# Kernel optimization log

Measured on AMD Instinct MI355X. Metric: run time of the kernel, lower is better.

## Reference

```python
"""Hybrid bidirectional encoder block: parallel multi-scale pooling mixer and bidirectional RWKV-7 time mixer
merged by per-channel sigmoid gates, then a squared-ReLU MLP, then a final RMSNorm.

Inputs:  x_prompt (BATCH, SEQ, D_MODEL), x_sample (DEC_BATCH, DEC_SEQ, D_MODEL), per-layer weights stacked on a leading DEPTH axis.
Outputs: (y_prompt (BATCH, SEQ, D_MODEL), y_sample (DEC_BATCH, DEC_SEQ, D_MODEL)), both computed with the same weights.
"""
import jax, jax.numpy as jnp
from jax import lax
import numpy as np

D_MODEL = 1024
BATCH = 32
SEQ = 2048
DEPTH = 1
DEC_BATCH = 2
DEC_SEQ = 16384

POOL_GROUPS = 4
POOL_GROUP_DIM = 128
POOL_WIDTH = POOL_GROUPS * POOL_GROUP_DIM
POOL_WINDOWS = (2, 4, 8, 16)
HEAD_DIM = 64
N_HEADS = D_MODEL // HEAD_DIM
RWKV_WIDTH = N_HEADS * HEAD_DIM
DECAY_LORA = 64
AAA_LORA = 64
GATE_LORA = 128
D_FF = 4 * D_MODEL
N_BRANCHES = 2
RMS_EPS = 1e-6
GN_EPS = 64e-5
L2_EPS = 1e-12

COL_POOL = 0
COL_R = COL_POOL + POOL_WIDTH
COL_K = COL_R + RWKV_WIDTH
COL_V = COL_K + RWKV_WIDTH
COL_W = COL_V + RWKV_WIDTH
COL_A = COL_W + DECAY_LORA
COL_G = COL_A + AAA_LORA
COL_GATE = COL_G + GATE_LORA
IN_COLS = COL_GATE + N_BRANCHES * D_MODEL
SHIFT_WIDTH = COL_GATE - COL_R


def rms_norm(x, g):
    xf = x.astype(jnp.float32)
    y = xf * lax.rsqrt(jnp.mean(xf * xf, axis=-1, keepdims=True) + RMS_EPS)
    return (y * g.astype(jnp.float32)).astype(x.dtype)


def centred_shift_mix(z, mu_prev, mu_next):
    z_prev = jnp.pad(z, ((0, 0), (1, 0), (0, 0)))[:, :-1]
    z_next = jnp.pad(z, ((0, 0), (0, 1), (0, 0)))[:, 1:]
    return z + mu_prev * (z_prev - z) + mu_next * (z_next - z)


def multiscale_pool(u):
    B, S, _ = u.shape
    ug = u.reshape(B, S, POOL_GROUPS, POOL_GROUP_DIM).astype(jnp.float32)
    cs = jnp.concatenate([jnp.zeros((B, 1, POOL_GROUPS, POOL_GROUP_DIM), jnp.float32),
                          jnp.cumsum(ug, axis=1)], axis=1)
    t = np.arange(S)
    outs = []
    for gi, w in enumerate(POOL_WINDOWS):
        lo = np.maximum(t - w // 2, 0)
        hi = np.minimum(t + w // 2 - 1, S - 1)
        cnt = (hi - lo + 1).astype(np.float32)[None, :, None]
        csg = cs[:, :, gi]
        outs.append((csg[:, hi + 1] - csg[:, lo]) / cnt - ug[:, :, gi])
    return jnp.stack(outs, axis=2)


def wkv7_scan(r, k, v, w, kk, a, reverse):
    B, _, H, N = r.shape
    xs = tuple(jnp.moveaxis(t_, 1, 0) for t_ in (r, k, v, w, -kk, kk * a))

    def step(state, inp):
        r_t, k_t, v_t, w_t, a_t, b_t = inp
        sa = jnp.einsum('bhvk,bhk->bhv', state, a_t)
        state = (state * w_t[:, :, None, :] + sa[..., None] * b_t[:, :, None, :]
                 + v_t[..., None] * k_t[:, :, None, :])
        return state, jnp.einsum('bhvk,bhk->bhv', state, r_t)

    s0 = jnp.zeros((B, H, N, N), jnp.float32)
    _, ys = lax.scan(step, s0, xs, reverse=reverse)
    return jnp.moveaxis(ys, 0, 1)


def head_group_norm(y, w, b):
    mean = jnp.mean(y, axis=-1, keepdims=True)
    var = jnp.mean(jnp.square(y - mean), axis=-1, keepdims=True)
    return ((y - mean) * lax.rsqrt(var + GN_EPS) * w.reshape(N_HEADS, HEAD_DIM).astype(jnp.float32)
            + b.reshape(N_HEADS, HEAD_DIM).astype(jnp.float32))


def rwkv_branch(zr, zk, zv, zw, za, zg, k_k, k_a, r_k, w0_f, w_up_f, a0_f, a_up_f,
                w0_b, w_up_b, a0_b, a_up_b, g_up, ln_w, ln_b):
    B, S, _ = zr.shape
    heads = lambda t_: t_.astype(jnp.float32).reshape(B, S, N_HEADS, HEAD_DIM)
    r, k, v = heads(zr), heads(zk), heads(zv)
    kk = heads(zk * k_k)
    kk = kk / jnp.maximum(jnp.linalg.norm(kk, axis=-1, keepdims=True), L2_EPS)
    k_a_h = k_a.reshape(N_HEADS, HEAD_DIM).astype(jnp.float32)
    tw = jnp.tanh(zw)
    y_sum = jnp.zeros_like(r)
    k_sum = jnp.zeros_like(r)
    for w0, w_up, a0, a_up, rev in ((w0_f, w_up_f, a0_f, a_up_f, False),
                                    (w0_b, w_up_b, a0_b, a_up_b, True)):
        w_raw = (w0 + tw @ w_up).astype(jnp.float32)
        w = jnp.exp(-jnp.exp(-jax.nn.softplus(-w_raw) - 0.5))
        a = heads(jax.nn.sigmoid(a0 + za @ a_up))
        k_d = k * (1.0 + (a - 1.0) * k_a_h)
        y_sum = y_sum + wkv7_scan(r, k_d, v, heads(w), kk, a, rev)
        k_sum = k_sum + k_d
    y = head_group_norm(y_sum, ln_w, ln_b)
    y = y + jnp.sum(r * k_sum * r_k.astype(jnp.float32), axis=-1, keepdims=True) * v
    g = jax.nn.sigmoid(zg) @ g_up
    return (y.reshape(B, S, RWKV_WIDTH) * g.astype(jnp.float32)).astype(zr.dtype)


def encoder_layer(x, g_mix, w_in, b_gate, mu_prev, mu_next, pool_w, pool_scale, w_pool_br,
                  k_k, k_a, r_k, w0_f, w_up_f, a0_f, a_up_f, w0_b, w_up_b, a0_b, a_up_b,
                  g_up, ln_w, ln_b, w_rwkv_br, w_out, g_ffn, w_ff1, w_ff2):
    B, S, _ = x.shape
    xn = rms_norm(x, g_mix)
    z = xn @ w_in
    pooled = multiscale_pool(z[..., COL_POOL:COL_R])
    pooled = jnp.einsum('bsgc,gcd->bsgd', pooled, pool_w.astype(jnp.float32))
    pooled = (pooled.reshape(B, S, POOL_WIDTH) * pool_scale.astype(jnp.float32)).astype(x.dtype)
    pool_out = pooled @ w_pool_br
    zs = centred_shift_mix(z[..., COL_R:COL_GATE], mu_prev, mu_next)
    o = lambda c0, c1: zs[..., c0 - COL_R:c1 - COL_R]
    rw = rwkv_branch(o(COL_R, COL_K), o(COL_K, COL_V), o(COL_V, COL_W), o(COL_W, COL_A),
                     o(COL_A, COL_G), o(COL_G, COL_GATE), k_k, k_a, r_k, w0_f, w_up_f, a0_f, a_up_f,
                     w0_b, w_up_b, a0_b, a_up_b, g_up, ln_w, ln_b)
    rwkv_out = rw @ w_rwkv_br
    gates = jax.nn.sigmoid(z[..., COL_GATE:] + b_gate)
    merged = gates[..., :D_MODEL] * pool_out + gates[..., D_MODEL:] * rwkv_out
    x = x + merged @ w_out
    hn = rms_norm(x, g_ffn)
    return x + jnp.square(jax.nn.relu(hn @ w_ff1)) @ w_ff2


def setup_inputs(seed: int = 0) -> dict:
    key = jax.random.key(seed)
    ks = iter(jax.random.split(key, 40))
    nrm = lambda shape, scale: scale * jax.random.normal(next(ks), shape, jnp.float32)
    uni = lambda shape, lo, hi: jax.random.uniform(next(ks), shape, jnp.float32, lo, hi)
    L = DEPTH
    return {
        "x_prompt": nrm((BATCH, SEQ, D_MODEL), 1.0),
        "x_sample": nrm((DEC_BATCH, DEC_SEQ, D_MODEL), 1.0),
        "g_mix": 1.0 + nrm((L, D_MODEL), 0.05),
        "w_in": nrm((L, D_MODEL, IN_COLS), D_MODEL ** -0.5),
        "b_gate": nrm((L, N_BRANCHES * D_MODEL), 0.1),
        "mu_prev": uni((L, SHIFT_WIDTH), 0.1, 0.5),
        "mu_next": uni((L, SHIFT_WIDTH), 0.1, 0.5),
        "pool_w": nrm((L, POOL_GROUPS, POOL_GROUP_DIM, POOL_GROUP_DIM), POOL_GROUP_DIM ** -0.5),
        "pool_scale": 1.0 + nrm((L, POOL_WIDTH), 0.1),
        "w_pool_br": nrm((L, POOL_WIDTH, D_MODEL), POOL_WIDTH ** -0.5),
        "k_k": 0.85 + nrm((L, RWKV_WIDTH), 0.05),
        "k_a": 1.0 + nrm((L, RWKV_WIDTH), 0.05),
        "r_k": nrm((L, N_HEADS, HEAD_DIM), 0.1),
        "w0_f": uni((L, RWKV_WIDTH), -5.0, 1.0),
        "w_up_f": nrm((L, DECAY_LORA, RWKV_WIDTH), 0.5 * DECAY_LORA ** -0.5),
        "a0_f": nrm((L, RWKV_WIDTH), 0.5),
        "a_up_f": nrm((L, AAA_LORA, RWKV_WIDTH), 0.5 * AAA_LORA ** -0.5),
        "w0_b": uni((L, RWKV_WIDTH), -5.0, 1.0),
        "w_up_b": nrm((L, DECAY_LORA, RWKV_WIDTH), 0.5 * DECAY_LORA ** -0.5),
        "a0_b": nrm((L, RWKV_WIDTH), 0.5),
        "a_up_b": nrm((L, AAA_LORA, RWKV_WIDTH), 0.5 * AAA_LORA ** -0.5),
        "g_up": nrm((L, GATE_LORA, RWKV_WIDTH), GATE_LORA ** -0.5),
        "ln_w": 1.0 + nrm((L, RWKV_WIDTH), 0.05),
        "ln_b": nrm((L, RWKV_WIDTH), 0.02),
        "w_rwkv_br": nrm((L, RWKV_WIDTH, D_MODEL), RWKV_WIDTH ** -0.5),
        "w_out": nrm((L, D_MODEL, D_MODEL), D_MODEL ** -0.5),
        "g_ffn": 1.0 + nrm((L, D_MODEL), 0.05),
        "w_ff1": nrm((L, D_MODEL, D_FF), D_MODEL ** -0.5),
        "w_ff2": nrm((L, D_FF, D_MODEL), D_FF ** -0.5),
        "g_final": 1.0 + nrm((D_MODEL,), 0.05),
    }


def reference(x_prompt, x_sample, g_mix, w_in, b_gate, mu_prev, mu_next, pool_w, pool_scale,
              w_pool_br, k_k, k_a, r_k, w0_f, w_up_f, a0_f, a_up_f, w0_b, w_up_b, a0_b, a_up_b,
              g_up, ln_w, ln_b, w_rwkv_br, w_out, g_ffn, w_ff1, w_ff2, g_final):
    def trunk(x):
        for l in range(DEPTH):
            x = encoder_layer(x, g_mix[l], w_in[l], b_gate[l], mu_prev[l], mu_next[l], pool_w[l],
                              pool_scale[l], w_pool_br[l], k_k[l], k_a[l], r_k[l], w0_f[l], w_up_f[l],
                              a0_f[l], a_up_f[l], w0_b[l], w_up_b[l], a0_b[l], a_up_b[l], g_up[l],
                              ln_w[l], ln_b[l], w_rwkv_br[l], w_out[l], g_ffn[l], w_ff1[l], w_ff2[l])
        return rms_norm(x, g_final)

    y_prompt = trunk(x_prompt)
    y_sample = trunk(x_sample)
    return (y_prompt, y_sample)
```

## Files before the change

kernel.hip:

```cpp
#include <hip/hip_runtime.h>
#include <hip/hip_cooperative_groups.h>
#include <cstdio>
namespace cg = cooperative_groups;

#define LAS __attribute__((address_space(3)))
typedef unsigned short bf16_t;
typedef short bf16x8 __attribute__((ext_vector_type(8)));
typedef float f32x4 __attribute__((ext_vector_type(4)));
typedef float f32x2 __attribute__((ext_vector_type(2)));
typedef unsigned u32x4 __attribute__((ext_vector_type(4)));
typedef unsigned u32x2 __attribute__((ext_vector_type(2)));

constexpr int T_TOK = 98304, DM = 1024, TP = 65536;
constexpr int ZLD = 3840;
constexpr int COL_R = 512, COL_K = 1536, COL_V = 2560, COL_W = 3584, COL_A = 3648, COL_G = 3712;
constexpr size_t MiB = 1ull << 20;
constexpr size_t OFF_WIN = 0, OFF_WEFF = 12 * MiB, OFF_WRBR = 13 * MiB, OFF_WOUT = 15 * MiB, OFF_WFF1 = 17 * MiB, OFF_WFF2 = 25 * MiB, OFF_WG = 33 * MiB;
constexpr size_t OFF_ROWSQ = 34 * MiB, OFF_ROWSQ2 = 34 * MiB + 512 * 1024, OFF_QUEUE = 35 * MiB, OFF_BONUS = 36 * MiB;
constexpr size_t OFF_R1 = 48 * MiB, OFF_Z = 240 * MiB;
constexpr size_t OFF_POOLED = OFF_R1, OFF_SG = OFF_R1 + 96 * MiB, OFF_XN2 = OFF_Z, OFF_GATES = OFF_Z + 192 * MiB, OFF_MERGED = OFF_Z + 576 * MiB;
constexpr size_t OFF_X1B = OFF_R1, OFF_X1 = OFF_Z, OFF_HLO = OFF_Z + 384 * MiB;
constexpr size_t U_BYTES = (size_t)T_TOK * 1024 * 2;

struct Params {
    const float *x_prompt, *x_sample, *g_mix, *w_in, *b_gate, *mu_prev, *mu_next, *pool_w, *pool_scale, *w_pool_br, *k_k, *k_a, *r_k,
        *w0_f, *w_up_f, *a0_f, *a_up_f, *w0_b, *w_up_b, *a0_b, *a_up_b, *g_up, *ln_w, *ln_b, *w_rwkv_br, *w_out, *g_ffn, *w_ff1, *w_ff2, *g_final;
    float* out; unsigned char* ws;
};

__device__ __forceinline__ float bf_lo(unsigned w) { return __uint_as_float(w << 16); }
__device__ __forceinline__ float bf_hi(unsigned w) { return __uint_as_float(w & 0xFFFF0000u); }
__device__ __forceinline__ unsigned pk_bf16(float lo, float hi) { unsigned r; asm("v_cvt_pk_bf16_f32 %0, %1, %2" : "=v"(r) : "v"(lo), "v"(hi)); return r; }
__device__ __forceinline__ float sigmoidf_(float x) { return 1.0f / (1.0f + __expf(-x)); }
template <int CTRL> __device__ __forceinline__ float dppf(float x) { return __int_as_float(__builtin_amdgcn_update_dpp(0, __float_as_int(x), CTRL, 0xF, 0xF, true)); }
__device__ __forceinline__ float red4(float x) { x += dppf<0xB1>(x); x += dppf<0x4E>(x); return x; }
__device__ __forceinline__ float red8(float x) { x = red4(x); x += dppf<0x141>(x); return x; }
__device__ __forceinline__ float red16(float x) { x = red8(x); x += dppf<0x140>(x); return x; }
__device__ __forceinline__ int opaque_tid() { int t = threadIdx.x; asm volatile("" : "+v"(t)); return t; }
__device__ __forceinline__ const float* xrow(const Params& p, int t) { return t < TP ? p.x_prompt + (size_t)t * DM : p.x_sample + (size_t)(t - TP) * DM; }
__device__ __forceinline__ void seq_of(int t, int& base, int& len) { if (t < TP) { base = t & ~2047; len = 2048; } else { base = TP + ((t - TP) & ~16383); len = 16384; } }

namespace pg8 {
constexpr int BM = 256, BK = 64, HALF = 128, HTB = HALF * BK * 2, STAGE_BYTES = 8 * HTB, NXCD = 8, WGM = 8;
__device__ __forceinline__ int lds_byte(int r, int c) { const int st = (r >> 4) * 2 + (c >> 5), rr = r & 15, cc = c & 31, ob = rr * 64 + cc * 2; return st * 1024 + (ob ^ (((ob >> 9) & 1) << 5)); }
__device__ __forceinline__ void stage_rc(int b, int& R, int& C) { const int st = b / 1024, sb = b % 1024, swz = sb ^ (((sb >> 9) & 1) << 5); R = (st >> 1) * 16 + swz / 64; C = (st & 1) * 32 + (swz % 64) / 2; }
__device__ __forceinline__ int perm32(int rho) { const int n = rho >> 4, i = rho & 15; return 8 * (i >> 2) + 4 * n + (i & 3); }
struct Unit { int pm, pn; };
struct Gemm { const bf16_t* A; const bf16_t* Bt; int M, N, K, lda, ldb; };
struct StaticOrder {
    int nM, nN, nwg, G, c;
    __device__ void init(int M, int N, int G_, int c_) { nM = M / BM; nN = N / BM; nwg = nM * nN; G = G_; c = c_; }
    __device__ bool next(int i, Unit& u) const {
        const long L = (long)i * G + c; if (L >= nwg) return false;
        int wgid = (int)L; { const int q = nwg / NXCD, r = nwg % NXCD, xcd = wgid % NXCD, off = wgid / NXCD; wgid = (xcd < r ? xcd * (q + 1) : r * (q + 1) + (xcd - r) * q) + off; }
        const int nig = WGM * nN, gid = wgid / nig, fm = gid * WGM, gsz = (nM - fm) < WGM ? (nM - fm) : WGM;
        u.pm = fm + ((wgid % nig) % gsz); u.pn = (wgid % nig) / gsz; return true;
    }
};

template <class Epi>
__device__ __forceinline__ void gemm_phase(LAS unsigned char* lds, const Gemm g, const StaticOrder& S, const Epi& E) {
    const int tid = opaque_tid();
    const int wid = __builtin_amdgcn_readfirstlane(tid >> 6), lane = tid & 63, wr = wid >> 2, wc = wid & 3, fr = lane & 15, fq = lane >> 4;
// ... 20 lines not shown
#define PG8_BAR __builtin_amdgcn_s_barrier()
#define PG8_SCHED __builtin_amdgcn_sched_barrier(0)
    Unit cur, nxt; int ui = 0;
    if (!S.next(0, cur)) return;
    f32x4 acc[2][2][4][2];
#pragma unroll
    for (int a = 0; a < 2; ++a)
#pragma unroll
        for (int b = 0; b < 2; ++b)
#pragma unroll
            for (int m = 0; m < 4; ++m)
#pragma unroll
                for (int n = 0; n < 2; ++n) acc[a][b][m][n] = (f32x4){0.f, 0.f, 0.f, 0.f};
    bf16x8 At[4][2], B0[2][2], B1[2][2];
    const char* cA = (const char*)g.A + (size_t)cur.pm * tstepA; const char* cB = (const char*)g.Bt + (size_t)cur.pn * tstepB;
    PG8_STAGE(PG8_SB(0, 0), cB, voffB); PG8_STAGE(PG8_SA(0, 0), cA, voffA); PG8_STAGE(PG8_SB(0, 1), cB + hstepB, voffB); PG8_STAGE(PG8_SA(0, 1), cA + hstepA, voffA);
    if (wr == 1) PG8_BAR;
    PG8_WAIT_V(4); PG8_BAR;
    PG8_STAGE(PG8_SB(1, 0), cB + kstep, voffB); PG8_STAGE(PG8_SA(1, 0), cA + kstep, voffA); PG8_STAGE(PG8_SB(1, 1), cB + hstepB + kstep, voffB);
    PG8_WAIT_V(6); PG8_BAR;
    for (;;) {
        const bool has_next = S.next(ui + 1, nxt);
        const char* nA = has_next ? (const char*)g.A + (size_t)nxt.pm * tstepA : cA; const char* nB = has_next ? (const char*)g.Bt + (size_t)nxt.pn * tstepB : cB;
#pragma unroll 1
        for (int t = 0; t < nt; t += 2) {
            const bool last = (t == nt - 2);
            const char* a1 = cA + (size_t)(t + 1) * kstep;
            const char* a2 = last ? nA : cA + (size_t)(t + 2) * kstep; const char* b2 = last ? nB : cB + (size_t)(t + 2) * kstep;
            const char* a3 = a2 + kstep; const char* b3 = b2 + kstep;
            PG8_LDB(B0, 0, 0); PG8_SCHED; PG8_LDA(At, 0, 0); PG8_STAGE(PG8_SA(1, 1), a1 + hstepA, voffA);
            PG8_WAIT_L(8); PG8_BAR; PG8_WAIT_L(0); PG8_MMA(0, 0, At, B0); PG8_BAR; PG8_SCHED;
            PG8_LDB(B1, 0, 1); PG8_STAGE(PG8_SB(0, 0), b2, voffB);
            PG8_BAR; PG8_WAIT_L(0); PG8_MMA(0, 1, At, B1); PG8_BAR;
            PG8_LDA(At, 0, 1); PG8_STAGE(PG8_SA(0, 0), a2, voffA);
            PG8_BAR; PG8_WAIT_L(0); PG8_MMA(1, 0, At, B0); PG8_BAR; PG8_SCHED;
            PG8_STAGE(PG8_SB(0, 1), b2 + hstepB, voffB);
            PG8_WAIT_V(6); PG8_BAR; PG8_MMA(1, 1, At, B1); PG8_BAR;
            PG8_LDB(B0, 1, 0); PG8_SCHED; PG8_LDA(At, 1, 0); PG8_STAGE(PG8_SA(0, 1), a2 + hstepA, voffA);
            PG8_WAIT_L(8); PG8_BAR; PG8_WAIT_L(0); PG8_MMA(0, 0, At, B0); PG8_BAR; PG8_SCHED;
            PG8_LDB(B1, 1, 1); PG8_STAGE(PG8_SB(1, 0), b3, voffB);
            PG8_BAR; PG8_WAIT_L(0); PG8_MMA(0, 1, At, B1); PG8_BAR;
            PG8_LDA(At, 1, 1); PG8_STAGE(PG8_SA(1, 0), a3, voffA);
            PG8_BAR; PG8_WAIT_L(0); PG8_MMA(1, 0, At, B0); PG8_BAR; PG8_SCHED;
            PG8_STAGE(PG8_SB(1, 1), b3 + hstepB, voffB);
            PG8_WAIT_V(6); PG8_BAR; PG8_MMA(1, 1, At, B1); PG8_BAR;
        }
        E(acc, cur, wr, wc, fr, fq);
        if (!has_next) break;
#pragma unroll
        for (int a = 0; a < 2; ++a)
#pragma unroll
            for (int b = 0; b < 2; ++b)
#pragma unroll
                for (int m = 0; m < 4; ++m)
#pragma unroll
                    for (int n = 0; n < 2; ++n) acc[a][b][m][n] = (f32x4){0.f, 0.f, 0.f, 0.f};
        cur = nxt; cA = nA; cB = nB; ++ui;
    }
    PG8_WAIT_V(0);
    if (wr == 0) PG8_BAR;
    PG8_BAR;
#undef PG8_SA
#undef PG8_SB
#undef PG8_STAGE
#undef PG8_LDA
#undef PG8_LDB
#undef PG8_MMA
#undef PG8_WAIT_V
#undef PG8_WAIT_L
#undef PG8_BAR
#undef PG8_SCHED
}
// ... 53 lines not shown
        *(u32x4*)(H + (size_t)row * 2048 + (col - cshift)) = pack8(a, b); } } }
};
struct EpiAddInPlace {
    float* X;
    __device__ __forceinline__ void operator()(EPI_ACC) const { EPI_LOOP_BEGIN EPI_BJ f32x4* ptr = (f32x4*)(X + (size_t)row * 1024 + col); ptr[0] = ptr[0] + v0; ptr[1] = ptr[1] + v1; } } }
};
struct EpiFinal {
    float* X; float* rowsq;
    __device__ __forceinline__ void operator()(EPI_ACC) const { EPI_LOOP_BEGIN float ss = 0.f; EPI_BJ f32x4* ptr = (f32x4*)(X + (size_t)row * 1024 + col); const f32x4 a = ptr[0] + v0, b = ptr[1] + v1; ptr[0] = a; ptr[1] = b;
#pragma unroll
        for (int j = 0; j < 4; ++j) ss += a[j] * a[j] + b[j] * b[j]; }
        ss += __shfl_xor(ss, 16); ss += __shfl_xor(ss, 32); if (fq == 0) atomicAdd(rowsq + row, ss); } }
};

template <class Epi>
__device__ __forceinline__ void run_gemm(unsigned char* shm, const bf16_t* A, int lda, const bf16_t* Bt, int ldb, int N, int K, const Epi& E) {
    pg8::Gemm g; g.A = A; g.Bt = Bt; g.M = T_TOK; g.N = N; g.K = K; g.lda = lda; g.ldb = ldb;
    pg8::StaticOrder S; S.init(T_TOK, N, (int)gridDim.x, (int)blockIdx.x);
    pg8::gemm_phase<Epi>((LAS unsigned char*)shm, g, S, E);
}

__device__ void transpose_cvt(unsigned char* shm, const float* src, int K, int N, bf16_t* dst, int ldd, const float* kscale) {
    float* tile = (float*)shm;
    const int tid = opaque_tid(), ntk = K / 64, ntn = N / 64;
    for (int t = blockIdx.x; t < ntk * ntn; t += gridDim.x) {
        const int tk = t / ntn, tn = t % ntn;
#pragma unroll
        for (int i = 0; i < 8; ++i) { const int kl = (tid >> 6) + 8 * i, nl = tid & 63; const int k = tk * 64 + kl;
            tile[kl * 65 + nl] = src[(size_t)k * N + tn * 64 + nl] * (kscale ? kscale[k] : 1.0f); }
        __syncthreads();
#pragma unroll
        for (int i = 0; i < 8; ++i) { const int nl = (tid >> 6) + 8 * i, kl = tid & 63;
// ... 33 lines not shown
    transpose_cvt(shm, p.g_up, 128, 1024, (bf16_t*)(ws + OFF_WG), 256, nullptr);
    { bf16_t* wg = (bf16_t*)(ws + OFF_WG); for (int i = gtid; i < 1024 * 128; i += gn) wg[(size_t)(i >> 7) * 256 + 128 + (i & 127)] = 0; }
    { bf16_t* we = (bf16_t*)(ws + OFF_WEFF);
      for (int i = gtid; i < 512 * 1024; i += gn) { const int k = i >> 10, n = i & 1023, gI = k >> 7; const float* pw = p.pool_w + (size_t)k * 128; float acc = 0.f;
          for (int d = 0; d < 128; ++d) acc += pw[d] * p.pool_scale[gI * 128 + d] * p.w_pool_br[(size_t)(gI * 128 + d) * 1024 + n];
          we[(size_t)n * 512 + k] = (bf16_t)(pk_bf16(acc, 0.f) & 0xFFFFu); } }
    rmsnorm_rows(p, p.g_mix, (bf16_t*)(ws + OFF_R1));
}

#define LDS_BAR() do { asm volatile("s_waitcnt lgkmcnt(0)" ::: "memory"); __builtin_amdgcn_s_barrier(); asm volatile("" ::: "memory"); } while (0)
constexpr int N_SAMPLE_ITEMS = 128, N_ITEMS = N_SAMPLE_ITEMS + 1024;

template <int LPR, int DIR>
__device__ __forceinline__ void scan_item(const Params& p, unsigned char* shm, const int tid, const int tbase, const int L, const int h, const int half) {
    constexpr int dir = DIR;
    constexpr int EC = 64 / LPR, RPW = 64 / LPR, NS = EC / 2;
    float* sW = (float*)shm; float* sAV = sW + 2048; float* sBV = sW + 4096; float* sKD = sW + 6144; float* sWR = sW + 8192; float* sR = sW + 10240; float* sV = sW + 12288; float* sY = sW + 14336;
    float* sBK = sW + 16384;
    bf16_t* sTW = (bf16_t*)(sW + 16384 + 64);
    bf16_t* sZA = sTW + 32 * 72;
    const int lane = tid & 63, wv = tid >> 6;
    const bf16_t* zall = (const bf16_t*)(p.ws + OFF_Z);
    const int tokA = tid >> 4, q = tid & 15;
    const int rowS = (LPR == 16 ? half * 32 : 0) + wv * RPW + lane / LPR, gS = lane % LPR;
    const int NC = L / 32;
    bf16_t* ybuf = (bf16_t*)p.out + (dir ? (size_t)T_TOK * 1024 : 0);
    float* bonus = (float*)(p.ws + OFF_BONUS) + (dir ? (size_t)T_TOK * 16 : 0);
    const float* w_up = dir ? p.w_up_b : p.w_up_f; const float* a_up = dir ? p.a_up_b : p.a_up_f;
    const float* w0 = dir ? p.w0_b : p.w0_f; const float* a0 = dir ? p.a0_b : p.a0_f;
    const int mat = wv >> 2, cbk = wv & 3, colB = cbk * 16 + (lane & 15), quad = lane >> 4;
    u32x4* sBF = (u32x4*)(shm + 84 * 1024);
    { const float* up = mat ? a_up : w_up;
#pragma unroll
      for (int kb = 0; kb < 2; ++kb) { float f[8];
#pragma unroll
          for (int j = 0; j < 8; ++j) f[j] = up[(size_t)(kb * 32 + quad * 8 + j) * 1024 + h * 64 + colB];
          u32x4 w; w.x = pk_bf16(f[0], f[1]); w.y = pk_bf16(f[2], f[3]); w.z = pk_bf16(f[4], f[5]); w.w = pk_bf16(f[6], f[7]); sBF[kb * 512 + tid] = w; } }
    const float c0B = (mat ? a0 : w0)[h * 64 + colB];
    const float kaB = p.k_a[h * 64 + colB];
    int colz[5];
    float* sMU = (float*)(shm + 76 * 1024);
#pragma unroll
    for (int gi = 0; gi < 5; ++gi) colz[gi] = (gi == 0 ? COL_R + h * 64 : gi == 1 ? COL_K + h * 64 : gi == 2 ? COL_V + h * 64 : gi == 3 ? COL_W : COL_A) + 4 * q;
    if (tid < 320) { const int gi = tid >> 6, c = tid & 63; const int col = (gi == 0 ? COL_R + h * 64 : gi == 1 ? COL_K + h * 64 : gi == 2 ? COL_V + h * 64 : gi == 3 ? COL_W : COL_A) + c - COL_R;
        sMU[gi * 64 + c] = p.mu_prev[col]; sMU[320 + gi * 64 + c] = p.mu_next[col]; }
    else if (tid < 384) sMU[640 + (tid - 320)] = p.k_k[h * 64 + (tid - 320)];
    else if (tid < 448) sMU[704 + (tid - 384)] = p.r_k[h * 64 + (tid - 384)];
    __syncthreads();
    f32x2 s[NS];
#pragma unroll
    for (int j = 0; j < NS; ++j) s[j] = (f32x2){0.f, 0.f};
    u32x2 zc[5], zp[5], zn[5];
    auto load_chunk = [&](int ci) {
        const int t = tbase + 32 * (dir ? NC - 1 - ci : ci) + tokA; const bool hasPrev = t > tbase, hasNext = t < tbase + L - 1;
        const bf16_t* zr = zall + (size_t)t * ZLD;
#pragma unroll
        for (int gi = 0; gi < 5; ++gi) { zc[gi] = *(const u32x2*)(zr + colz[gi]); zp[gi] = (u32x2){0u, 0u}; zn[gi] = (u32x2){0u, 0u};
            if (hasPrev) zp[gi] = *(const u32x2*)(zr - ZLD + colz[gi]);
            if (hasNext) zn[gi] = *(const u32x2*)(zr + ZLD + colz[gi]); }
    };
    load_chunk(0);
    for (int ci = 0; ci < NC; ++ci) {
        const int t0 = tbase + 32 * (dir ? NC - 1 - ci : ci);
        { float zs[5][4];
#pragma unroll
          for (int gi = 0; gi < 5; ++gi) {
// ... 29 lines not shown
#pragma unroll
              for (int j = 0; j < 4; ++j) { const int idx = (rb * 16 + quad * 4 + j) * 64 + colB; const float pre = c0B + acc[j];
                  if (mat == 0) { const float w = __expf(-0.6065306597f * sigmoidf_(pre)); sW[idx] = w; sWR[idx] = w * sR[idx]; }
                  else { const float a = sigmoidf_(pre); const float k = sKD[idx]; sKD[idx] = k * (1.0f + (a - 1.0f) * kaB); sBV[idx] = -sAV[idx] * a; } }
          } }
        LDS_BAR();
        { const f32x4 r4 = *(const f32x4*)(sR + tokA * 64 + 4 * q), b4 = *(const f32x4*)(sBV + tokA * 64 + 4 * q), k4 = *(const f32x4*)(sKD + tokA * 64 + 4 * q);
          float br = 0.f, kr = 0.f, cb = 0.f; const f32x4 rk4 = *(const f32x4*)(sMU + 704 + 4 * q);
#pragma unroll
          for (int j = 0; j < 4; ++j) { br += b4[j] * r4[j]; kr += k4[j] * r4[j]; cb += r4[j] * k4[j] * rk4[j]; }
          br = red16(br); kr = red16(kr); cb = red16(cb);
          if (q == 0) { sBK[tokA * 2] = br; sBK[tokA * 2 + 1] = kr; if (half == 0) bonus[(size_t)(t0 + tokA) * 16 + h] = cb; } }
        LDS_BAR();
        {
            constexpr int NV = EC / 4;
            struct Ops { f32x4 w[NV], a[NV], b[NV], k[NV], q[NV]; float v; f32x2 bk; };
            auto ld = [&](Ops& o, int i) { const int tk = DIR ? 31 - i : i; const int off = tk * 64 + 4 * gS;
#pragma unroll
                for (int c = 0; c < NV; ++c) { o.w[c] = *(const f32x4*)(sW + off + 32 * c); o.a[c] = *(const f32x4*)(sAV + off + 32 * c); o.b[c] = *(const f32x4*)(sBV + off + 32 * c);
                    o.k[c] = *(const f32x4*)(sKD + off + 32 * c); o.q[c] = *(const f32x4*)(sWR + off + 32 * c); }
                o.v = sV[tk * 64 + rowS]; o.bk = *(const f32x2*)(sBK + tk * 2); };
            auto step = [&](const Ops& cur, int i) {
                f32x2 sa2 = (f32x2){0.f, 0.f}, yp2 = (f32x2){0.f, 0.f};
#pragma unroll
                for (int c = 0; c < NV; ++c) {
                    sa2 = __builtin_elementwise_fma(s[2 * c], (f32x2){cur.a[c][0], cur.a[c][1]}, sa2); sa2 = __builtin_elementwise_fma(s[2 * c + 1], (f32x2){cur.a[c][2], cur.a[c][3]}, sa2);
                    yp2 = __builtin_elementwise_fma(s[2 * c], (f32x2){cur.q[c][0], cur.q[c][1]}, yp2); yp2 = __builtin_elementwise_fma(s[2 * c + 1], (f32x2){cur.q[c][2], cur.q[c][3]}, yp2); }
                float sa = sa2.x + sa2.y, yp = yp2.x + yp2.y;
                if constexpr (LPR == 8) { sa = red8(sa); yp = red8(yp); } else { sa = red16(sa); yp = red16(yp); }
                const f32x2 vv = (f32x2){cur.v, cur.v}, sasa = (f32x2){sa, sa};
#pragma unroll
                for (int c = 0; c < NV; ++c) {
                    s[2 * c] = __builtin_elementwise_fma(s[2 * c], (f32x2){cur.w[c][0], cur.w[c][1]}, __builtin_elementwise_fma(sasa, (f32x2){cur.b[c][0], cur.b[c][1]}, vv * (f32x2){cur.k[c][0], cur.k[c][1]}));
                    s[2 * c + 1] = __builtin_elementwise_fma(s[2 * c + 1], (f32x2){cur.w[c][2], cur.w[c][3]}, __builtin_elementwise_fma(sasa, (f32x2){cur.b[c][2], cur.b[c][3]}, vv * (f32x2){cur.k[c][2], cur.k[c][3]})); }
                const float y = yp + sa * cur.bk.x + cur.v * cur.bk.y;
                if (gS == 0) sY[(DIR ? 31 - i : i) * 64 + rowS] = y;
            };
            Ops o0, o1; ld(o0, 0);
#pragma unroll 1
            for (int i = 0; i < 32; i += 2) {
                ld(o1, i + 1);
                step(o0, i);
                ld(o0, min(i + 2, 31));
                step(o1, i + 1);
            }
        }
        LDS_BAR();
        if (LPR == 8 || (q >> 3) == half) { const f32x4 y4 = *(const f32x4*)(sY + tokA * 64 + 4 * q); u32x2 w; w.x = pk_bf16(y4[0], y4[1]); w.y = pk_bf16(y4[2], y4[3]);
          *(u32x2*)(ybuf + (size_t)(t0 + tokA) * 1024 + h * 64 + 4 * q) = w; }
    }
}

__device__ void scan_phase(const Params& p, unsigned char* shm) {
    int* sItem = (int*)(shm + 80 * 1024);
    const int tid = opaque_tid();
    unsigned* queue = (unsigned*)(p.ws + OFF_QUEUE);
    for (;;) {
        if (tid == 0) *sItem = (int)atomicAdd(queue, 1u);
        __syncthreads();
        const int item = *sItem;
        __syncthreads();
        if (item >= N_ITEMS) break;
        if (item < N_SAMPLE_ITEMS) {
            const int half = item & 1, j = item >> 1;
            if (j & 1) scan_item<16, 1>(p, shm, tid, TP + (j >> 5) * 16384, 16384, (j >> 1) & 15, half); else scan_item<16, 0>(p, shm, tid, TP + (j >> 5) * 16384, 16384, (j >> 1) & 15, half);
        } else { const int j = item - N_SAMPLE_ITEMS;
            if (j & 1) scan_item<8, 1>(p, shm, tid, (j >> 5) * 2048, 2048, (j >> 1) & 15, 0); else scan_item<8, 0>(p, shm, tid, (j >> 5) * 2048, 2048, (j >> 1) & 15, 0); }
        __syncthreads();
    }
}

__device__ void mix_phase(const Params& p) {
    const int tidx = opaque_tid(); const int lane = tidx & 63, wave = (blockIdx.x * 512 + tidx) >> 6, nw = (gridDim.x * 512) >> 6;
    const bf16_t* zall = (const bf16_t*)(p.ws + OFF_Z);
    bf16_t* yf = (bf16_t*)p.out; const bf16_t* yb = (const bf16_t*)p.out + (size_t)T_TOK * 1024;
    const float* bonus_f = (const float*)(p.ws + OFF_BONUS); const float* bonus_b = bonus_f + (size_t)T_TOK * 16;
    bf16_t* pooled = (bf16_t*)(p.ws + OFF_POOLED); bf16_t* sg = (bf16_t*)(p.ws + OFF_SG);
    const int hL = lane >> 2;
    for (int t = wave; t < T_TOK; t += nw) {
        int tbase, L; seq_of(t, tbase, L); const int pos = t - tbase; const bool hasPrev = pos > 0, hasNext = pos < L - 1;
        const bf16_t* zr = zall + (size_t)t * ZLD;
        { const int c0 = lane * 16; float y[16];
          { const u32x4 a0 = *(const u32x4*)(yf + (size_t)t * 1024 + c0), a1 = *(const u32x4*)(yf + (size_t)t * 1024 + c0 + 8);
            const u32x4 b0 = *(const u32x4*)(yb + (size_t)t * 1024 + c0), b1 = *(const u32x4*)(yb + (size_t)t * 1024 + c0 + 8);
            f32x4 fa, fb, ga, gb; unpack8(a0, fa, fb); unpack8(b0, ga, gb);
#pragma unroll
            for (int j = 0; j < 4; ++j) { y[j] = fa[j] + ga[j]; y[4 + j] = fb[j] + gb[j]; }
            unpack8(a1, fa, fb); unpack8(b1, ga, gb);
#pragma unroll
            for (int j = 0; j < 4; ++j) { y[8 + j] = fa[j] + ga[j]; y[12 + j] = fb[j] + gb[j]; } }
          float sm = 0.f;
#pragma unroll
          for (int j = 0; j < 16; ++j) sm += y[j];
          const float mean = red4(sm) * (1.0f / 64.0f); float vs = 0.f;
// ... 17 lines not shown
          for (int i = 0; i < 4; ++i) { const f32x4 lw = *(const f32x4*)(p.ln_w + c0 + 4 * i), lb = *(const f32x4*)(p.ln_b + c0 + 4 * i);
#pragma unroll
              for (int j = 0; j < 4; ++j) o[4 * i + j] = (y[4 * i + j] - mean) * rstd * lw[j] + lb[j] + bon * vv[4 * i + j]; }
          u32x4 w0, w1; w0.x = pk_bf16(o[0], o[1]); w0.y = pk_bf16(o[2], o[3]); w0.z = pk_bf16(o[4], o[5]); w0.w = pk_bf16(o[6], o[7]);
          w1.x = pk_bf16(o[8], o[9]); w1.y = pk_bf16(o[10], o[11]); w1.z = pk_bf16(o[12], o[13]); w1.w = pk_bf16(o[14], o[15]);
          *(u32x4*)(yf + (size_t)t * 1024 + c0) = w0; *(u32x4*)(yf + (size_t)t * 1024 + c0 + 8) = w1; }
        { const int c = 2 * lane; const bf16_t* zc = zr + COL_G + c; const unsigned wc_ = *(const unsigned*)zc; const unsigned wp = hasPrev ? *(const unsigned*)(zc - ZLD) : 0u, wn = hasNext ? *(const unsigned*)(zc + ZLD) : 0u;
          const float mp0 = p.mu_prev[COL_G - COL_R + c], mp1 = p.mu_prev[COL_G - COL_R + c + 1], mn0 = p.mu_next[COL_G - COL_R + c], mn1 = p.mu_next[COL_G - COL_R + c + 1];
          const float c0v = bf_lo(wc_), c1v = bf_hi(wc_);
          const float z0 = c0v + mp0 * (bf_lo(wp) - c0v) + mn0 * (bf_lo(wn) - c0v), z1 = c1v + mp1 * (bf_hi(wp) - c1v) + mn1 * (bf_hi(wn) - c1v);
          *(unsigned*)(sg + (size_t)t * 256 + c) = pk_bf16(sigmoidf_(z0), sigmoidf_(z1)); *(unsigned*)(sg + (size_t)t * 256 + 128 + c) = 0u; }
        { const int c = lane * 8, gi = lane >> 4, w = 2 << gi; const int lo = max(pos - (w >> 1), 0), hi = min(pos + (w >> 1) - 1, L - 1);
          float sum[8];
#pragma unroll
          for (int j = 0; j < 8; ++j) sum[j] = 0.f;
          for (int r = lo; r <= hi; ++r) { f32x4 a, b; unpack8(*(const u32x4*)(zall + (size_t)(tbase + r) * ZLD + c), a, b);
#pragma unroll
              for (int j = 0; j < 4; ++j) { sum[j] += a[j]; sum[4 + j] += b[j]; } }
          const float icnt = 1.0f / (float)(hi - lo + 1); f32x4 a, b; unpack8(*(const u32x4*)(zr + c), a, b); f32x4 oa, ob;
#pragma unroll
          for (int j = 0; j < 4; ++j) { oa[j] = sum[j] * icnt - a[j]; ob[j] = sum[4 + j] * icnt - b[j]; }
          *(u32x4*)(pooled + (size_t)t * 512 + c) = pack8(oa, ob); }
    }
}

__device__ void final_phase(const Params& p) {
    const int tidx = opaque_tid(); const int lane = tidx & 63, wave = (blockIdx.x * 512 + tidx) >> 6, nw = (gridDim.x * 512) >> 6;
    const float* x2 = (const float*)(p.ws + OFF_X1); const float* rowsq2 = (const float*)(p.ws + OFF_ROWSQ2);
    f32x4 gv[4];
#pragma unroll
    for (int i = 0; i < 4; ++i) gv[i] = *(const f32x4*)(p.g_final + lane * 4 + 256 * i);
// ... 15 lines not shown
    cg::this_grid().sync();
    mix_phase(p);
    cg::this_grid().sync();
    rmsnorm_rows(p, p.g_mix, (bf16_t*)(ws + OFF_XN2));
    { EpiMulInPlace E; E.Y = (bf16_t*)p.out; run_gemm(shm, (const bf16_t*)(ws + OFF_SG), 256, (const bf16_t*)(ws + OFF_WG), 256, 1024, 256, E); }
    cg::this_grid().sync();
    { EpiGates E; E.G = (bf16_t*)(ws + OFF_GATES); E.bias = p.b_gate; run_gemm(shm, (const bf16_t*)(ws + OFF_XN2), 1024, (const bf16_t*)(ws + OFF_WIN) + (size_t)3840 * 1024, 1024, 2048, 1024, E); }
    cg::this_grid().sync();
    { EpiPool E; E.P = (bf16_t*)(ws + OFF_MERGED); E.G = (const bf16_t*)(ws + OFF_GATES); run_gemm(shm, (const bf16_t*)(ws + OFF_POOLED), 512, (const bf16_t*)(ws + OFF_WEFF), 512, 1024, 512, E); }
    { EpiMerge E; E.P = (bf16_t*)(ws + OFF_MERGED); E.G = (const bf16_t*)(ws + OFF_GATES); run_gemm(shm, (const bf16_t*)p.out, 1024, (const bf16_t*)(ws + OFF_WRBR), 1024, 1024, 1024, E); }
    cg::this_grid().sync();
    { EpiOut E; E.xp = p.x_prompt; E.xs = p.x_sample; E.X1 = (float*)(ws + OFF_X1); E.X1B = (bf16_t*)(ws + OFF_X1B); E.rowsq = (float*)(ws + OFF_ROWSQ); run_gemm(shm, (const bf16_t*)(ws + OFF_MERGED), 1024, (const bf16_t*)(ws + OFF_WOUT), 1024, 1024, 1024, E); }
    cg::this_grid().sync();
    { EpiFF1 E; E.Hlo = (bf16_t*)(ws + OFF_HLO); E.Hhi = (bf16_t*)p.out; E.rowsq = (const float*)(ws + OFF_ROWSQ); run_gemm(shm, (const bf16_t*)(ws + OFF_X1B), 1024, (const bf16_t*)(ws + OFF_WFF1), 1024, 4096, 1024, E); }
    cg::this_grid().sync();
    { EpiAddInPlace E; E.X = (float*)(ws + OFF_X1); run_gemm(shm, (const bf16_t*)(ws + OFF_HLO), 2048, (const bf16_t*)(ws + OFF_WFF2), 4096, 1024, 2048, E); }
    { EpiFinal E; E.X = (float*)(ws + OFF_X1); E.rowsq = (float*)(ws + OFF_ROWSQ2); run_gemm(shm, (const bf16_t*)p.out, 2048, (const bf16_t*)(ws + OFF_WFF2) + 2048, 4096, 1024, 2048, E); }
    cg::this_grid().sync();
    final_phase(p);
}

extern "C" void kernel_launch(void* const* d_in, const int* in_sizes, int n_in, void* d_out, int out_size, void* d_ws, size_t ws_size, hipStream_t stream) {
    constexpr size_t kDynLds = 131072;
    static int grid_blocks = 0;
    if (!grid_blocks) {
        hipFuncSetAttribute((const void*)fwd_megakernel, hipFuncAttributeMaxDynamicSharedMemorySize, (int)kDynLds);
        int dev = 0, cus = 0, per_cu = 0;
        hipGetDevice(&dev);
        hipDeviceGetAttribute(&cus, hipDeviceAttributeMultiprocessorCount, dev);
        hipOccupancyMaxActiveBlocksPerMultiprocessor(&per_cu, fwd_megakernel, 512, kDynLds);
        if (per_cu < 1) per_cu = 1;
        grid_blocks = cus;
// ... 10 lines not shown
```

Baseline: 10.35 ms.

## Fuse split FF2 GEMMs, double rows per scan lane, block mix-phase tokens

The two half-K FF2 GEMMs become one K=4096 GEMM whose A operand switches from the low hidden buffer to the high one partway through the K loop. This removes a read-modify-write pass over the fp32 residual and one GEMM prologue. The WKV scan now gives each lane two state rows and runs only on waves 0-3, so the other waves sit idle during the recurrence. The mix phase assigns each wave a contiguous block of tokens and unrolls the pooling window loads into a fixed 16-row predicated window. bf16 packing now uses a compiler conversion and sigmoid uses a fast reciprocal.

After: 10.02 ms. 1.03x faster.

```diff
diff --git a/kernel.hip b/kernel.hip
--- a/kernel.hip
+++ b/kernel.hip
@@ -30,8 +30,9 @@
 
 __device__ __forceinline__ float bf_lo(unsigned w) { return __uint_as_float(w << 16); }
 __device__ __forceinline__ float bf_hi(unsigned w) { return __uint_as_float(w & 0xFFFF0000u); }
-__device__ __forceinline__ unsigned pk_bf16(float lo, float hi) { unsigned r; asm("v_cvt_pk_bf16_f32 %0, %1, %2" : "=v"(r) : "v"(lo), "v"(hi)); return r; }
-__device__ __forceinline__ float sigmoidf_(float x) { return 1.0f / (1.0f + __expf(-x)); }
+typedef __bf16 bf16x2_t __attribute__((ext_vector_type(2)));
+__device__ __forceinline__ unsigned pk_bf16(float lo, float hi) { f32x2 v = {lo, hi}; bf16x2_t b = __builtin_convertvector(v, bf16x2_t); return __builtin_bit_cast(unsigned, b); }
+__device__ __forceinline__ float sigmoidf_(float x) { return __builtin_amdgcn_rcpf(1.0f + __expf(-x)); }
 template <int CTRL> __device__ __forceinline__ float dppf(float x) { return __int_as_float(__builtin_amdgcn_update_dpp(0, __float_as_int(x), CTRL, 0xF, 0xF, true)); }
 __device__ __forceinline__ float red4(float x) { x += dppf<0xB1>(x); x += dppf<0x4E>(x); return x; }
 __device__ __forceinline__ float red8(float x) { x = red4(x); x += dppf<0x141>(x); return x; }
@@ -46,7 +47,7 @@
 __device__ __forceinline__ void stage_rc(int b, int& R, int& C) { const int st = b / 1024, sb = b % 1024, swz = sb ^ (((sb >> 9) & 1) << 5); R = (st >> 1) * 16 + swz / 64; C = (st & 1) * 32 + (swz % 64) / 2; }
 __device__ __forceinline__ int perm32(int rho) { const int n = rho >> 4, i = rho & 15; return 8 * (i >> 2) + 4 * n + (i & 3); }
 struct Unit { int pm, pn; };
-struct Gemm { const bf16_t* A; const bf16_t* Bt; int M, N, K, lda, ldb; };
+struct Gemm { const bf16_t* A; const bf16_t* Bt; int M, N, K, lda, ldb; const bf16_t* A2; int ks; };
 struct StaticOrder {
     int nM, nN, nwg, G, c;
     __device__ void init(int M, int N, int G_, int c_) { nM = M / BM; nN = N / BM; nwg = nM * nN; G = G_; c = c_; }
@@ -97,6 +98,8 @@
                 for (int n = 0; n < 2; ++n) acc[a][b][m][n] = (f32x4){0.f, 0.f, 0.f, 0.f};
     bf16x8 At[4][2], B0[2][2], B1[2][2];
     const char* cA = (const char*)g.A + (size_t)cur.pm * tstepA; const char* cB = (const char*)g.Bt + (size_t)cur.pn * tstepB;
+    const bool two = g.A2 != nullptr; const int ks = two ? g.ks : (1 << 30);
+    const char* cA2 = two ? (const char*)g.A2 + (size_t)cur.pm * tstepA : cA;
     PG8_STAGE(PG8_SB(0, 0), cB, voffB); PG8_STAGE(PG8_SA(0, 0), cA, voffA); PG8_STAGE(PG8_SB(0, 1), cB + hstepB, voffB); PG8_STAGE(PG8_SA(0, 1), cA + hstepA, voffA);
     if (wr == 1) PG8_BAR;
     PG8_WAIT_V(4); PG8_BAR;
@@ -105,11 +108,12 @@
     for (;;) {
         const bool has_next = S.next(ui + 1, nxt);
         const char* nA = has_next ? (const char*)g.A + (size_t)nxt.pm * tstepA : cA; const char* nB = has_next ? (const char*)g.Bt + (size_t)nxt.pn * tstepB : cB;
+        const char* nA2 = (two && has_next) ? (const char*)g.A2 + (size_t)nxt.pm * tstepA : cA2;
 #pragma unroll 1
         for (int t = 0; t < nt; t += 2) {
             const bool last = (t == nt - 2);
-            const char* a1 = cA + (size_t)(t + 1) * kstep;
-            const char* a2 = last ? nA : cA + (size_t)(t + 2) * kstep; const char* b2 = last ? nB : cB + (size_t)(t + 2) * kstep;
+            const char* a1 = (t + 1 < ks) ? cA + (size_t)(t + 1) * kstep : cA2 + (size_t)(t + 1 - ks) * kstep;
+            const char* a2 = last ? nA : ((t + 2 < ks) ? cA + (size_t)(t + 2) * kstep : cA2 + (size_t)(t + 2 - ks) * kstep); const char* b2 = last ? nB : cB + (size_t)(t + 2) * kstep;
             const char* a3 = a2 + kstep; const char* b3 = b2 + kstep;
             PG8_LDB(B0, 0, 0); PG8_SCHED; PG8_LDA(At, 0, 0); PG8_STAGE(PG8_SA(1, 1), a1 + hstepA, voffA);
             PG8_WAIT_L(8); PG8_BAR; PG8_WAIT_L(0); PG8_MMA(0, 0, At, B0); PG8_BAR; PG8_SCHED;
@@ -138,7 +142,7 @@
                 for (int m = 0; m < 4; ++m)
 #pragma unroll
                     for (int n = 0; n < 2; ++n) acc[a][b][m][n] = (f32x4){0.f, 0.f, 0.f, 0.f};
-        cur = nxt; cA = nA; cB = nB; ++ui;
+        cur = nxt; cA = nA; cA2 = nA2; cB = nB; ++ui;
     }
     PG8_WAIT_V(0);
     if (wr == 0) PG8_BAR;
@@ -222,8 +226,8 @@
 };
 
 template <class Epi>
-__device__ __forceinline__ void run_gemm(unsigned char* shm, const bf16_t* A, int lda, const bf16_t* Bt, int ldb, int N, int K, const Epi& E) {
-    pg8::Gemm g; g.A = A; g.Bt = Bt; g.M = T_TOK; g.N = N; g.K = K; g.lda = lda; g.ldb = ldb;
+__device__ __forceinline__ void run_gemm(unsigned char* shm, const bf16_t* A, int lda, const bf16_t* Bt, int ldb, int N, int K, const Epi& E, const bf16_t* A2 = nullptr, int ks = 0) {
+    pg8::Gemm g; g.A = A; g.Bt = Bt; g.M = T_TOK; g.N = N; g.K = K; g.lda = lda; g.ldb = ldb; g.A2 = A2; g.ks = ks;
     pg8::StaticOrder S; S.init(T_TOK, N, (int)gridDim.x, (int)blockIdx.x);
     pg8::gemm_phase<Epi>((LAS unsigned char*)shm, g, S, E);
 }
@@ -287,7 +291,7 @@
 template <int LPR, int DIR>
 __device__ __forceinline__ void scan_item(const Params& p, unsigned char* shm, const int tid, const int tbase, const int L, const int h, const int half) {
     constexpr int dir = DIR;
-    constexpr int EC = 64 / LPR, RPW = 64 / LPR, NS = EC / 2;
+    constexpr int EC = 64 / LPR, RPW = 2 * (64 / LPR), NS = EC / 2;
     float* sW = (float*)shm; float* sAV = sW + 2048; float* sBV = sW + 4096; float* sKD = sW + 6144; float* sWR = sW + 8192; float* sR = sW + 10240; float* sV = sW + 12288; float* sY = sW + 14336;
     float* sBK = sW + 16384;
     bf16_t* sTW = (bf16_t*)(sW + 16384 + 64);
@@ -295,7 +299,7 @@
     const int lane = tid & 63, wv = tid >> 6;
     const bf16_t* zall = (const bf16_t*)(p.ws + OFF_Z);
     const int tokA = tid >> 4, q = tid & 15;
-    const int rowS = (LPR == 16 ? half * 32 : 0) + wv * RPW + lane / LPR, gS = lane % LPR;
+    const int rowS = (LPR == 16 ? half * 32 : 0) + (wv & 3) * RPW + 2 * (lane / LPR), gS = lane % LPR;
     const int NC = L / 32;
     bf16_t* ybuf = (bf16_t*)p.out + (dir ? (size_t)T_TOK * 1024 : 0);
     float* bonus = (float*)(p.ws + OFF_BONUS) + (dir ? (size_t)T_TOK * 16 : 0);
@@ -320,9 +324,9 @@
     else if (tid < 384) sMU[640 + (tid - 320)] = p.k_k[h * 64 + (tid - 320)];
     else if (tid < 448) sMU[704 + (tid - 384)] = p.r_k[h * 64 + (tid - 384)];
     __syncthreads();
-    f32x2 s[NS];
-#pragma unroll
-    for (int j = 0; j < NS; ++j) s[j] = (f32x2){0.f, 0.f};
+    f32x2 s[2][NS];
+#pragma unroll
+    for (int j = 0; j < NS; ++j) { s[0][j] = (f32x2){0.f, 0.f}; s[1][j] = (f32x2){0.f, 0.f}; }
     u32x2 zc[5], zp[5], zn[5];
     auto load_chunk = [&](int ci) {
         const int t = tbase + 32 * (dir ? NC - 1 - ci : ci) + tokA; const bool hasPrev = t > tbase, hasNext = t < tbase + L - 1;
@@ -382,35 +386,44 @@
         LDS_BAR();
         {
             constexpr int NV = EC / 4;
-            struct Ops { f32x4 w[NV], a[NV], b[NV], k[NV], q[NV]; float v; f32x2 bk; };
+            struct Ops { f32x4 w[NV], a[NV], b[NV], k[NV], q[NV]; f32x2 v; f32x2 bk; };
             auto ld = [&](Ops& o, int i) { const int tk = DIR ? 31 - i : i; const int off = tk * 64 + 4 * gS;
 #pragma unroll
                 for (int c = 0; c < NV; ++c) { o.w[c] = *(const f32x4*)(sW + off + 32 * c); o.a[c] = *(const f32x4*)(sAV + off + 32 * c); o.b[c] = *(const f32x4*)(sBV + off + 32 * c);
                     o.k[c] = *(const f32x4*)(sKD + off + 32 * c); o.q[c] = *(const f32x4*)(sWR + off + 32 * c); }
-                o.v = sV[tk * 64 + rowS]; o.bk = *(const f32x2*)(sBK + tk * 2); };
+                o.v = *(const f32x2*)(sV + tk * 64 + rowS); o.bk = *(const f32x2*)(sBK + tk * 2); };
             auto step = [&](const Ops& cur, int i) {
-                f32x2 sa2 = (f32x2){0.f, 0.f}, yp2 = (f32x2){0.f, 0.f};
-#pragma unroll
-                for (int c = 0; c < NV; ++c) {
-                    sa2 = __builtin_elementwise_fma(s[2 * c], (f32x2){cur.a[c][0], cur.a[c][1]}, sa2); sa2 = __builtin_elementwise_fma(s[2 * c + 1], (f32x2){cur.a[c][2], cur.a[c][3]}, sa2);
-                    yp2 = __builtin_elementwise_fma(s[2 * c], (f32x2){cur.q[c][0], cur.q[c][1]}, yp2); yp2 = __builtin_elementwise_fma(s[2 * c + 1], (f32x2){cur.q[c][2], cur.q[c][3]}, yp2); }
-                float sa = sa2.x + sa2.y, yp = yp2.x + yp2.y;
-                if constexpr (LPR == 8) { sa = red8(sa); yp = red8(yp); } else { sa = red16(sa); yp = red16(yp); }
-                const f32x2 vv = (f32x2){cur.v, cur.v}, sasa = (f32x2){sa, sa};
-#pragma unroll
-                for (int c = 0; c < NV; ++c) {
-                    s[2 * c] = __builtin_elementwise_fma(s[2 * c], (f32x2){cur.w[c][0], cur.w[c][1]}, __builtin_elementwise_fma(sasa, (f32x2){cur.b[c][0], cur.b[c][1]}, vv * (f32x2){cur.k[c][0], cur.k[c][1]}));
-                    s[2 * c + 1] = __builtin_elementwise_fma(s[2 * c + 1], (f32x2){cur.w[c][2], cur.w[c][3]}, __builtin_elementwise_fma(sasa, (f32x2){cur.b[c][2], cur.b[c][3]}, vv * (f32x2){cur.k[c][2], cur.k[c][3]})); }
-                const float y = yp + sa * cur.bk.x + cur.v * cur.bk.y;
-                if (gS == 0) sY[(DIR ? 31 - i : i) * 64 + rowS] = y;
+                float sa[2], yp[2];
+#pragma unroll
+                for (int r = 0; r < 2; ++r) {
+                    f32x2 sa2 = (f32x2){0.f, 0.f}, yp2 = (f32x2){0.f, 0.f};
+#pragma unroll
+                    for (int c = 0; c < NV; ++c) {
+                        sa2 = __builtin_elementwise_fma(s[r][2 * c], (f32x2){cur.a[c][0], cur.a[c][1]}, sa2); sa2 = __builtin_elementwise_fma(s[r][2 * c + 1], (f32x2){cur.a[c][2], cur.a[c][3]}, sa2);
+                        yp2 = __builtin_elementwise_fma(s[r][2 * c], (f32x2){cur.q[c][0], cur.q[c][1]}, yp2); yp2 = __builtin_elementwise_fma(s[r][2 * c + 1], (f32x2){cur.q[c][2], cur.q[c][3]}, yp2); }
+                    sa[r] = sa2.x + sa2.y; yp[r] = yp2.x + yp2.y; }
+#pragma unroll
+                for (int r = 0; r < 2; ++r) { if constexpr (LPR == 8) { sa[r] = red8(sa[r]); yp[r] = red8(yp[r]); } else { sa[r] = red16(sa[r]); yp[r] = red16(yp[r]); } }
+                f32x2 y;
+#pragma unroll
+                for (int r = 0; r < 2; ++r) { const float vr = r ? cur.v.y : cur.v.x;
+                    const f32x2 vv = (f32x2){vr, vr}, sasa = (f32x2){sa[r], sa[r]};
+#pragma unroll
+                    for (int c = 0; c < NV; ++c) {
+                        s[r][2 * c] = __builtin_elementwise_fma(s[r][2 * c], (f32x2){cur.w[c][0], cur.w[c][1]}, __builtin_elementwise_fma(sasa, (f32x2){cur.b[c][0], cur.b[c][1]}, vv * (f32x2){cur.k[c][0], cur.k[c][1]}));
+                        s[r][2 * c + 1] = __builtin_elementwise_fma(s[r][2 * c + 1], (f32x2){cur.w[c][2], cur.w[c][3]}, __builtin_elementwise_fma(sasa, (f32x2){cur.b[c][2], cur.b[c][3]}, vv * (f32x2){cur.k[c][2], cur.k[c][3]})); }
+                    const float yr = yp[r] + sa[r] * cur.bk.x + vr * cur.bk.y; if (r) y.y = yr; else y.x = yr; }
+                if (gS == 0) *(f32x2*)(sY + (DIR ? 31 - i : i) * 64 + rowS) = y;
             };
-            Ops o0, o1; ld(o0, 0);
+            if (wv < 4) {
+                Ops o0, o1; ld(o0, 0);
 #pragma unroll 1
-            for (int i = 0; i < 32; i += 2) {
-                ld(o1, i + 1);
-                step(o0, i);
-                ld(o0, min(i + 2, 31));
-                step(o1, i + 1);
+                for (int i = 0; i < 32; i += 2) {
+                    ld(o1, i + 1);
+                    step(o0, i);
+                    ld(o0, min(i + 2, 31));
+                    step(o1, i + 1);
+                }
             }
         }
         LDS_BAR();
@@ -429,11 +442,12 @@
         const int item = *sItem;
         __syncthreads();
         if (item >= N_ITEMS) break;
+        int tid2 = tid; asm volatile("" : "+v"(tid2));
         if (item < N_SAMPLE_ITEMS) {
             const int half = item & 1, j = item >> 1;
-            if (j & 1) scan_item<16, 1>(p, shm, tid, TP + (j >> 5) * 16384, 16384, (j >> 1) & 15, half); else scan_item<16, 0>(p, shm, tid, TP + (j >> 5) * 16384, 16384, (j >> 1) & 15, half);
+            if (j & 1) scan_item<16, 1>(p, shm, tid2, TP + (j >> 5) * 16384, 16384, (j >> 1) & 15, half); else scan_item<16, 0>(p, shm, tid2, TP + (j >> 5) * 16384, 16384, (j >> 1) & 15, half);
         } else { const int j = item - N_SAMPLE_ITEMS;
-            if (j & 1) scan_item<8, 1>(p, shm, tid, (j >> 5) * 2048, 2048, (j >> 1) & 15, 0); else scan_item<8, 0>(p, shm, tid, (j >> 5) * 2048, 2048, (j >> 1) & 15, 0); }
+            if (j & 1) scan_item<8, 1>(p, shm, tid2, (j >> 5) * 2048, 2048, (j >> 1) & 15, 0); else scan_item<8, 0>(p, shm, tid2, (j >> 5) * 2048, 2048, (j >> 1) & 15, 0); }
         __syncthreads();
     }
 }
@@ -445,7 +459,8 @@
     const float* bonus_f = (const float*)(p.ws + OFF_BONUS); const float* bonus_b = bonus_f + (size_t)T_TOK * 16;
     bf16_t* pooled = (bf16_t*)(p.ws + OFF_POOLED); bf16_t* sg = (bf16_t*)(p.ws + OFF_SG);
     const int hL = lane >> 2;
-    for (int t = wave; t < T_TOK; t += nw) {
+    const int tpw = (T_TOK + nw - 1) / nw;
+    for (int t = wave * tpw; t < min(T_TOK, (wave + 1) * tpw); ++t) {
         int tbase, L; seq_of(t, tbase, L); const int pos = t - tbase; const bool hasPrev = pos > 0, hasNext = pos < L - 1;
         const bf16_t* zr = zall + (size_t)t * ZLD;
         { const int c0 = lane * 16; float y[16];
@@ -493,7 +508,11 @@
           float sum[8];
 #pragma unroll
           for (int j = 0; j < 8; ++j) sum[j] = 0.f;
-          for (int r = lo; r <= hi; ++r) { f32x4 a, b; unpack8(*(const u32x4*)(zall + (size_t)(tbase + r) * ZLD + c), a, b);
+          u32x4 wr_[16];
+#pragma unroll
+          for (int d = 0; d < 16; ++d) { const int r = pos - 8 + d; wr_[d] = (u32x4){0u, 0u, 0u, 0u}; if (r >= lo && r <= hi) wr_[d] = *(const u32x4*)(zall + (size_t)(tbase + r) * ZLD + c); }
+#pragma unroll
+          for (int d = 0; d < 16; ++d) { f32x4 a, b; unpack8(wr_[d], a, b);
 #pragma unroll
               for (int j = 0; j < 4; ++j) { sum[j] += a[j]; sum[4 + j] += b[j]; } }
           const float icnt = 1.0f / (float)(hi - lo + 1); f32x4 a, b; unpack8(*(const u32x4*)(zr + c), a, b); f32x4 oa, ob;
@@ -539,8 +558,8 @@
     cg::this_grid().sync();
     { EpiFF1 E; E.Hlo = (bf16_t*)(ws + OFF_HLO); E.Hhi = (bf16_t*)p.out; E.rowsq = (const float*)(ws + OFF_ROWSQ); run_gemm(shm, (const bf16_t*)(ws + OFF_X1B), 1024, (const bf16_t*)(ws + OFF_WFF1), 1024, 4096, 1024, E); }
     cg::this_grid().sync();
-    { EpiAddInPlace E; E.X = (float*)(ws + OFF_X1); run_gemm(shm, (const bf16_t*)(ws + OFF_HLO), 2048, (const bf16_t*)(ws + OFF_WFF2), 4096, 1024, 2048, E); }
-    { EpiFinal E; E.X = (float*)(ws + OFF_X1); E.rowsq = (float*)(ws + OFF_ROWSQ2); run_gemm(shm, (const bf16_t*)p.out, 2048, (const bf16_t*)(ws + OFF_WFF2) + 2048, 4096, 1024, 2048, E); }
+    { EpiFinal E; E.X = (float*)(ws + OFF_X1); E.rowsq = (float*)(ws + OFF_ROWSQ2);
+      run_gemm(shm, (const bf16_t*)(ws + OFF_HLO), 2048, (const bf16_t*)(ws + OFF_WFF2), 4096, 1024, 4096, E, (const bf16_t*)p.out, 32); }
     cg::this_grid().sync();
     final_phase(p);
 }
```
